# Performance work log

Measured on AMD Instinct MI355X. Metric: run time of the kernel, lower is better.

## Reference

```python
"""Two layers of a hybrid decoder trunk with three parallel causal token mixers.

Each layer: x_n = RMSNorm(x); one combined input projection of x_n feeds
  A) short gated convolution  y = B * conv3(C * u)
  B) stick-breaking attention (sigmoid breaks, log-space stick products, strictly causal, no positions)
  C) differential attention (two softmax maps, learned lambda, QK-norm + rotary, per-head sub-norm)
each with a SiLU output gate, projected to D_MODEL, merged by per-channel sigmoid gates,
then one output projection added to the residual; then a gated per-layer input embedding is added.
Inputs: x (BATCH, SEQ, D_MODEL), p (DEPTH, BATCH, SEQ, 256), per-layer weights stacked on DEPTH.
Output: (BATCH, SEQ, D_MODEL).
"""
import math
import jax, jax.numpy as jnp
from jax import lax


D_MODEL = 1024
BATCH = 4
SEQ = 8192
DEPTH = 2

PLE_DIM = 256
N_BRANCH = 3
CONV_DIM = 512
CONV_WIDTH = 3
SB_HEADS = 8
SB_HEAD_DIM = 64
DIFF_HEADS = 4
DIFF_HEAD_DIM = 64
DIFF_V_DIM = 2 * DIFF_HEAD_DIM
ROPE_THETA = 10000.0
Q_BLOCK = 128
EPS = 1e-6
IN_SIZES = (CONV_DIM, CONV_DIM, CONV_DIM, CONV_DIM,
            SB_HEADS * SB_HEAD_DIM, SB_HEADS * SB_HEAD_DIM, SB_HEADS * SB_HEAD_DIM, SB_HEADS * SB_HEAD_DIM,
            DIFF_HEADS * 2 * DIFF_HEAD_DIM, DIFF_HEADS * 2 * DIFF_HEAD_DIM,
            DIFF_HEADS * DIFF_V_DIM, DIFF_HEADS * DIFF_V_DIM,
            N_BRANCH * D_MODEL)
IN_W = sum(IN_SIZES)


def _rmsnorm(x, w):
    xf = x.astype(jnp.float32)
    y = xf * lax.rsqrt(jnp.mean(xf * xf, axis=-1, keepdims=True) + EPS)
    return (y * w.astype(jnp.float32)).astype(x.dtype)


def _split_points():
    pts, acc = [], 0
    for s in IN_SIZES[:-1]:
        acc += s
        pts.append(acc)
    return pts


def _rope_tables(seq, dim, dtype):
    pos = jnp.arange(seq, dtype=jnp.float32)
    inv = 1.0 / (ROPE_THETA ** (jnp.arange(0, dim, 2, dtype=jnp.float32) / dim))
    ang = pos[:, None] * inv[None, :]
    return jnp.cos(ang).astype(dtype), jnp.sin(ang).astype(dtype)


def _rope(x, cos, sin):
    half = x.shape[-1] // 2
    x1, x2 = x[..., :half], x[..., half:]
    return jnp.concatenate([x1 * cos - x2 * sin, x1 * sin + x2 * cos], axis=-1)


def _causal_conv(v, w):
    width, seq = w.shape[0], v.shape[1]
    vp = jnp.pad(v, ((0, 0), (width - 1, 0), (0, 0)))
    out = w[0] * vp[:, 0:seq]
    for j in range(1, width):
        out = out + w[j] * vp[:, j:j + seq]
    return out


def _to_blocks(q):
    lead, s, d = q.shape[:-2], q.shape[-2], q.shape[-1]
    qb = q.reshape(*lead, s // Q_BLOCK, Q_BLOCK, d)
    return jnp.moveaxis(qb, -3, 0)


def _from_blocks(o):
    o = jnp.moveaxis(o, 0, -3)
    return o.reshape(*o.shape[:-3], o.shape[-3] * o.shape[-2], o.shape[-1])


def _stick_breaking_attention(q, k, v):
    seq = k.shape[-2]
    scale = q.shape[-1] ** -0.5
    kpos = jnp.arange(seq)

    def block(args):
        qi, bi = args
        z = jnp.einsum('bhqd,bhkd->bhqk', qi, k).astype(jnp.float32) * scale
        qpos = bi * Q_BLOCK + jnp.arange(Q_BLOCK)
        past = kpos[None, :] < qpos[:, None]
        log_keep = jnp.where(past, jax.nn.log_sigmoid(-z), 0.0)
        later = lax.cumsum(log_keep, axis=3, reverse=True) - log_keep
        weights = jnp.where(past, jnp.exp(jax.nn.log_sigmoid(z) + later), 0.0)
        return jnp.einsum('bhqk,bhkd->bhqd', weights.astype(v.dtype), v)

    out = lax.map(block, (_to_blocks(q), jnp.arange(seq // Q_BLOCK)))
    return _from_blocks(out)


def _diff_attention(q, k, v, lam):
    seq = k.shape[-2]
    scale = q.shape[-1] ** -0.5
    kpos = jnp.arange(seq)

    def block(args):
        qi, bi = args
        s = jnp.einsum('bhcqd,bhckd->bhcqk', qi, k).astype(jnp.float32) * scale
        qpos = bi * Q_BLOCK + jnp.arange(Q_BLOCK)
        causal = kpos[None, :] <= qpos[:, None]
        pr = jax.nn.softmax(jnp.where(causal, s, -jnp.inf), axis=-1)
        attn = pr[:, :, 0] - lam * pr[:, :, 1]
        return jnp.einsum('bhqk,bhkv->bhqv', attn.astype(v.dtype), v)

    out = lax.map(block, (_to_blocks(q), jnp.arange(seq // Q_BLOCK)))
    return _from_blocks(out)


def setup_inputs(seed: int = 0) -> dict:
    key = jax.random.key(seed)
    ks = jax.random.split(key, 20)

    def nrm(k, shape, scale):
        return jax.random.normal(k, shape, jnp.float32) * scale

    return {
        'x': nrm(ks[0], (BATCH, SEQ, D_MODEL), 1.0),
        'p': nrm(ks[1], (DEPTH, BATCH, SEQ, PLE_DIM), 1.0),
        'norm_w': 1.0 + nrm(ks[2], (DEPTH, D_MODEL), 0.05),
        'w_in': nrm(ks[3], (DEPTH, D_MODEL, IN_W), D_MODEL ** -0.5),
        'b_gate': nrm(ks[4], (DEPTH, N_BRANCH * D_MODEL), 0.01),
        'conv_w': nrm(ks[5], (DEPTH, CONV_WIDTH, CONV_DIM), CONV_WIDTH ** -0.5),
        'diff_q_norm': 1.0 + nrm(ks[6], (DEPTH, DIFF_HEAD_DIM), 0.05),
        'diff_k_norm': 1.0 + nrm(ks[7], (DEPTH, DIFF_HEAD_DIM), 0.05),
        'lam_q1': nrm(ks[8], (DEPTH, DIFF_HEAD_DIM), 0.1),
        'lam_k1': nrm(ks[9], (DEPTH, DIFF_HEAD_DIM), 0.1),
        'lam_q2': nrm(ks[10], (DEPTH, DIFF_HEAD_DIM), 0.1),
        'lam_k2': nrm(ks[11], (DEPTH, DIFF_HEAD_DIM), 0.1),
        'diff_subln': 1.0 + nrm(ks[12], (DEPTH, DIFF_V_DIM), 0.05),
        'w_out_conv': nrm(ks[13], (DEPTH, CONV_DIM, D_MODEL), CONV_DIM ** -0.5),
        'w_out_sb': nrm(ks[14], (DEPTH, SB_HEADS * SB_HEAD_DIM, D_MODEL), (SB_HEADS * SB_HEAD_DIM) ** -0.5),
        'w_out_diff': nrm(ks[15], (DEPTH, DIFF_HEADS * DIFF_V_DIM, D_MODEL), (DIFF_HEADS * DIFF_V_DIM) ** -0.5),
        'w_out': nrm(ks[16], (DEPTH, D_MODEL, D_MODEL), D_MODEL ** -0.5),
        'ple_norm': 1.0 + nrm(ks[17], (DEPTH, D_MODEL), 0.05),
        'w_ple_gate': nrm(ks[18], (DEPTH, D_MODEL, D_MODEL), D_MODEL ** -0.5),
        'w_ple': nrm(ks[19], (DEPTH, PLE_DIM, D_MODEL), PLE_DIM ** -0.5),
    }


def reference(x, p, norm_w, w_in, b_gate, conv_w, diff_q_norm, diff_k_norm,
              lam_q1, lam_k1, lam_q2, lam_k2, diff_subln, w_out_conv, w_out_sb,
              w_out_diff, w_out, ple_norm, w_ple_gate, w_ple):
    b, s, _ = x.shape
    cos, sin = _rope_tables(s, DIFF_HEAD_DIM, x.dtype)
    pts = _split_points()
    for i in range(DEPTH):
        xn = _rmsnorm(x, norm_w[i])
        proj = xn @ w_in[i]
        (c_b, c_c, c_u, c_z, s_q, s_k, s_v, s_z,
         d_q, d_k, d_v, d_z, g_logits) = jnp.split(proj, pts, axis=-1)

        y_a = c_b * _causal_conv(c_c * c_u, conv_w[i])
        y_a = (y_a * jax.nn.silu(c_z)) @ w_out_conv[i]

        def heads_sb(t):
            return t.reshape(b, s, SB_HEADS, SB_HEAD_DIM).transpose(0, 2, 1, 3)
        o_b = _stick_breaking_attention(heads_sb(s_q), heads_sb(s_k), heads_sb(s_v))
        o_b = o_b.transpose(0, 2, 1, 3).reshape(b, s, SB_HEADS * SB_HEAD_DIM)
        y_b = (o_b * jax.nn.silu(s_z)) @ w_out_sb[i]

        lam_init = 0.8 - 0.6 * math.exp(-0.3 * i)
        lam = (jnp.exp(jnp.sum(lam_q1[i].astype(jnp.float32) * lam_k1[i].astype(jnp.float32)))
               - jnp.exp(jnp.sum(lam_q2[i].astype(jnp.float32) * lam_k2[i].astype(jnp.float32)))
               + lam_init)
        qd = d_q.reshape(b, s, DIFF_HEADS, 2, DIFF_HEAD_DIM).transpose(0, 2, 3, 1, 4)
        kd = d_k.reshape(b, s, DIFF_HEADS, 2, DIFF_HEAD_DIM).transpose(0, 2, 3, 1, 4)
        qd = _rope(_rmsnorm(qd, diff_q_norm[i]), cos, sin)
        kd = _rope(_rmsnorm(kd, diff_k_norm[i]), cos, sin)
        vd = d_v.reshape(b, s, DIFF_HEADS, DIFF_V_DIM).transpose(0, 2, 1, 3)
        o_c = _diff_attention(qd, kd, vd, lam)
        o_c = _rmsnorm(o_c, diff_subln[i]) * (1.0 - lam_init)
        o_c = o_c.transpose(0, 2, 1, 3).reshape(b, s, DIFF_HEADS * DIFF_V_DIM)
        y_c = (o_c * jax.nn.silu(d_z)) @ w_out_diff[i]

        g = jax.nn.sigmoid(g_logits + b_gate[i]).reshape(b, s, N_BRANCH, D_MODEL)
        h = g[:, :, 0] * y_a + g[:, :, 1] * y_b + g[:, :, 2] * y_c
        x = x + h @ w_out[i]

        pg = jax.nn.sigmoid(_rmsnorm(x, ple_norm[i]) @ w_ple_gate[i])
        x = x + pg * (p[i] @ w_ple[i])
    return x
```

## Files before the change

### kernel.hip

```cpp
#include <hip/hip_runtime.h>
#include <hip/hip_cooperative_groups.h>
#include <cstdio>
#include <cstdint>
namespace cg = cooperative_groups;

#ifndef MK_MULTI
#define MK_MULTI 0
#endif
#ifndef PROBE_DUP
#define PROBE_DUP -1
#endif

typedef unsigned short bf16_t;
typedef short bf16x8 __attribute__((ext_vector_type(8)));
typedef float f32x16 __attribute__((ext_vector_type(16)));
typedef float f32x4 __attribute__((ext_vector_type(4)));
typedef float f32x2 __attribute__((ext_vector_type(2)));
typedef unsigned u32x4 __attribute__((ext_vector_type(4)));
typedef unsigned u32x2 __attribute__((ext_vector_type(2)));
typedef __bf16 bf2_t __attribute__((ext_vector_type(2)));
#define DI __device__ __forceinline__
#define MFMA(a, b, c) __builtin_amdgcn_mfma_f32_32x32x16_bf16((a), (b), (c), 0, 0, 0)

constexpr int kB = 4, kS = 8192, kT = kB * kS;
// ... 38 lines not shown
    u32x4 b = {pk2(v[8], v[9]), pk2(v[10], v[11]), pk2(v[12], v[13]), pk2(v[14], v[15])};
    *(u32x4*)dst = a; *(u32x4*)(dst + 8) = b;
}
DI f32x16 zero16() { f32x16 z; for (int i = 0; i < 16; ++i) z[i] = 0.f; return z; }
DI f32x16 splat16(float v) { f32x16 z; for (int i = 0; i < 16; ++i) z[i] = v; return z; }

typedef __attribute__((address_space(3))) void* lds_ptr_t;
#define MFMA16(a, b, c) __builtin_amdgcn_mfma_f32_16x16x32_bf16((a), (b), (c), 0, 0, 0)
DI int lds_byte(int r, int c) { const int st = (r >> 4) * 2 + (c >> 5), rr = r & 15, cc = c & 31, ob = rr * 64 + cc * 2; return st * 1024 + (ob ^ (((ob >> 9) & 1) << 5)); }
DI void stage_rc(int b, int& R, int& C) { const int st = b / 1024, sb = b % 1024, swz = sb ^ (((sb >> 9) & 1) << 5); R = (st >> 1) * 16 + swz / 64; C = (st & 1) * 32 + (swz % 64) / 2; }

DI void gemm8(f32x4 (&acc)[2][2][4][2], const bf16_t* __restrict__ Rm, const bf16_t* __restrict__ Cm, int K, char* shm) {
    constexpr int HT2 = 128 * 64 * 2;
    const int t = tid(), wid = t >> 6, lane = t & 63, wr = wid >> 2, wc = wid & 3, fr = lane & 15, fq = lane >> 4;
#define SA(b, hh) (shm + ((b) * 2 + (hh)) * HT2)
#define SB(b, hh) (shm + (4 + (b) * 2 + (hh)) * HT2)
    int gofs[2];
#pragma unroll
    for (int i = 0; i < 2; ++i) { int r_, c_; stage_rc(t * 16 + i * 8192, r_, c_); gofs[i] = r_ * K + c_; }
    const int wb = wid * 1024;
#define STAGE(P, BASE, br, kt) do { const bf16_t* g_ = (BASE) + (size_t)(br) * K + (size_t)(kt) * 64; \
        _Pragma("unroll") for (int i_ = 0; i_ < 2; ++i_) \
            __builtin_amdgcn_global_load_lds((const unsigned*)(g_ + gofs[i_]), (lds_ptr_t)((P) + wb + i_ * 8192), 16, 0, 0); } while (0)
#define LDA(dst, b, hh) _Pragma("unroll") for (int m = 0; m < 4; ++m) _Pragma("unroll") for (int k = 0; k < 2; ++k) \
        dst[m][k] = *(const bf16x8*)(SA(b, hh) + lds_byte(wr * 64 + m * 16 + fr, k * 32 + fq * 8))
#define LDB(dst, b, hh) _Pragma("unroll") for (int n = 0; n < 2; ++n) _Pragma("unroll") for (int k = 0; k < 2; ++k) \
        dst[n][k] = *(const bf16x8*)(SB(b, hh) + lds_byte(wc * 32 + n * 16 + fr, k * 32 + fq * 8))
#define MMA(ai, bj, At_, Bt_) do { __builtin_amdgcn_s_setprio(1); \
        _Pragma("unroll") for (int m = 0; m < 4; ++m) _Pragma("unroll") for (int n = 0; n < 2; ++n) _Pragma("unroll") for (int k = 0; k < 2; ++k) \
            acc[ai][bj][m][n] = MFMA16(At_[m][k], Bt_[n][k], acc[ai][bj][m][n]); \
        __builtin_amdgcn_s_setprio(0); } while (0)
#define WAIT_V(n) asm volatile("s_waitcnt vmcnt(" #n ")" ::: "memory")
#define WAIT_L(n) asm volatile("s_waitcnt lgkmcnt(" #n ")" ::: "memory")
#define BAR __builtin_amdgcn_s_barrier()
#define SCHED __builtin_amdgcn_sched_barrier(0)
#pragma unroll
    for (int a_ = 0; a_ < 2; ++a_)
#pragma unroll
        for (int b_ = 0; b_ < 2; ++b_)
#pragma unroll
            for (int m = 0; m < 4; ++m) { acc[a_][b_][m][0] = (f32x4){0.f, 0.f, 0.f, 0.f}; acc[a_][b_][m][1] = (f32x4){0.f, 0.f, 0.f, 0.f}; }
    bf16x8 At[4][2], B0[2][2], B1[2][2];
    const int nt = K >> 6;
    STAGE(SB(0, 0), Cm, 0, 0); STAGE(SA(0, 0), Rm, 0, 0);
    STAGE(SB(0, 1), Cm, 128, 0); STAGE(SA(0, 1), Rm, 128, 0);
    if (wr == 1) BAR;
    WAIT_V(4); BAR;
    STAGE(SB(1, 0), Cm, 0, 1); STAGE(SA(1, 0), Rm, 0, 1); STAGE(SB(1, 1), Cm, 128, 1);
    WAIT_V(6); BAR;
    for (int tt = 0; tt < nt - 2; tt += 2) {
        LDB(B0, 0, 0); SCHED; LDA(At, 0, 0); STAGE(SA(1, 1), Rm, 128, tt + 1);
        WAIT_L(8); BAR; WAIT_L(0); MMA(0, 0, At, B0); BAR; SCHED;
        LDB(B1, 0, 1); STAGE(SB(0, 0), Cm, 0, tt + 2);
        BAR; WAIT_L(0); MMA(0, 1, At, B1); BAR;
        LDA(At, 0, 1); STAGE(SA(0, 0), Rm, 0, tt + 2);
        BAR; WAIT_L(0); MMA(1, 0, At, B0); BAR; SCHED;
        STAGE(SB(0, 1), Cm, 128, tt + 2);
        WAIT_V(6); BAR; MMA(1, 1, At, B1); BAR;
        LDB(B0, 1, 0); SCHED; LDA(At, 1, 0); STAGE(SA(0, 1), Rm, 128, tt + 2);
        WAIT_L(8); BAR; WAIT_L(0); MMA(0, 0, At, B0); BAR; SCHED;
        LDB(B1, 1, 1); STAGE(SB(1, 0), Cm, 0, tt + 3);
        BAR; WAIT_L(0); MMA(0, 1, At, B1); BAR;
        LDA(At, 1, 1); STAGE(SA(1, 0), Rm, 0, tt + 3);
        BAR; WAIT_L(0); MMA(1, 0, At, B0); BAR; SCHED;
        STAGE(SB(1, 1), Cm, 128, tt + 3);
        WAIT_V(6); BAR; MMA(1, 1, At, B1); BAR;
    }
    { LDB(B0, 0, 0); LDA(At, 0, 0); STAGE(SA(1, 1), Rm, 128, nt - 1);
      BAR; WAIT_L(0); MMA(0, 0, At, B0); BAR;
      LDB(B1, 0, 1); BAR; WAIT_L(0); MMA(0, 1, At, B1); BAR;
      LDA(At, 0, 1); WAIT_V(4); BAR; WAIT_L(0); MMA(1, 0, At, B0); MMA(1, 1, At, B1); BAR; }
    { LDB(B0, 1, 0); LDA(At, 1, 0); WAIT_V(2); BAR; WAIT_L(0); MMA(0, 0, At, B0); BAR;
      LDB(B1, 1, 1); WAIT_V(0); BAR; WAIT_L(0); MMA(0, 1, At, B1); BAR;
      LDA(At, 1, 1); BAR; WAIT_L(0); MMA(1, 0, At, B0); MMA(1, 1, At, B1); BAR; }
    if (wr == 0) BAR;
#undef SA
#undef SB
#undef STAGE
#undef LDA
#undef LDB
#undef MMA
}

template <class Hook>
DI void gemm8_cat3(f32x4 (&acc)[2][2][4][2], const bf16_t* R0, const bf16_t* R1, const bf16_t* R2, const bf16_t* C0, const bf16_t* C1, const bf16_t* C2, char* shm, Hook hook) {
    constexpr int K = 512;
    constexpr int HT2 = 128 * 64 * 2;
    const int t = tid(), wid = t >> 6, lane = t & 63, wr = wid >> 2, wc = wid & 3, fr = lane & 15, fq = lane >> 4;
#define SA(b, hh) (shm + ((b) * 2 + (hh)) * HT2)
#define SB(b, hh) (shm + (4 + (b) * 2 + (hh)) * HT2)
    int gofs[2];
#pragma unroll
    for (int i = 0; i < 2; ++i) { int r_, c_; stage_rc(t * 16 + i * 8192, r_, c_); gofs[i] = r_ * K + c_; }
    const int wb = wid * 1024;
#define STAGE(P, BASE, br, kt) do { const int sg_ = (kt) >> 3; const bf16_t* g_ = (sg_ == 0 ? BASE##0 : sg_ == 1 ? BASE##1 : BASE##2) + (size_t)(br) * K + (size_t)((kt) & 7) * 64; \
        _Pragma("unroll") for (int i_ = 0; i_ < 2; ++i_) \
            __builtin_amdgcn_global_load_lds((const unsigned*)(g_ + gofs[i_]), (lds_ptr_t)((P) + wb + i_ * 8192), 16, 0, 0); } while (0)
#define LDA(dst, b, hh) _Pragma("unroll") for (int m = 0; m < 4; ++m) _Pragma("unroll") for (int k = 0; k < 2; ++k) \
        dst[m][k] = *(const bf16x8*)(SA(b, hh) + lds_byte(wr * 64 + m * 16 + fr, k * 32 + fq * 8))
#define LDB(dst, b, hh) _Pragma("unroll") for (int n = 0; n < 2; ++n) _Pragma("unroll") for (int k = 0; k < 2; ++k) \
        dst[n][k] = *(const bf16x8*)(SB(b, hh) + lds_byte(wc * 32 + n * 16 + fr, k * 32 + fq * 8))
#define MMA(ai, bj, At_, Bt_) do { __builtin_amdgcn_s_setprio(1); \
        _Pragma("unroll") for (int m = 0; m < 4; ++m) _Pragma("unroll") for (int n = 0; n < 2; ++n) _Pragma("unroll") for (int k = 0; k < 2; ++k) \
            acc[ai][bj][m][n] = MFMA16(At_[m][k], Bt_[n][k], acc[ai][bj][m][n]); \
        __builtin_amdgcn_s_setprio(0); } while (0)
#define WAIT_V(n) asm volatile("s_waitcnt vmcnt(" #n ")" ::: "memory")
#define WAIT_L(n) asm volatile("s_waitcnt lgkmcnt(" #n ")" ::: "memory")
#define BAR __builtin_amdgcn_s_barrier()
#define SCHED __builtin_amdgcn_sched_barrier(0)
#pragma unroll
    for (int a_ = 0; a_ < 2; ++a_)
#pragma unroll
        for (int b_ = 0; b_ < 2; ++b_)
#pragma unroll
            for (int m = 0; m < 4; ++m) { acc[a_][b_][m][0] = (f32x4){0.f, 0.f, 0.f, 0.f}; acc[a_][b_][m][1] = (f32x4){0.f, 0.f, 0.f, 0.f}; }
    bf16x8 At[4][2], B0[2][2], B1[2][2];
    const int nt = 24;
    STAGE(SB(0, 0), C, 0, 0); STAGE(SA(0, 0), R, 0, 0);
    STAGE(SB(0, 1), C, 128, 0); STAGE(SA(0, 1), R, 128, 0);
    if (wr == 1) BAR;
    WAIT_V(4); BAR;
    STAGE(SB(1, 0), C, 0, 1); STAGE(SA(1, 0), R, 0, 1); STAGE(SB(1, 1), C, 128, 1);
    WAIT_V(6); BAR;
#pragma unroll 1
    for (int tt = 0; tt < 8; tt += 2) {
        LDB(B0, 0, 0); SCHED; LDA(At, 0, 0); STAGE(SA(1, 1), R, 128, tt + 1);
        WAIT_L(8); BAR; WAIT_L(0); MMA(0, 0, At, B0); BAR; SCHED;
        LDB(B1, 0, 1); STAGE(SB(0, 0), C, 0, tt + 2);
        BAR; WAIT_L(0); MMA(0, 1, At, B1); BAR;
        LDA(At, 0, 1); STAGE(SA(0, 0), R, 0, tt + 2);
        BAR; WAIT_L(0); MMA(1, 0, At, B0); BAR; SCHED;
        STAGE(SB(0, 1), C, 128, tt + 2);
        WAIT_V(6); BAR; MMA(1, 1, At, B1); BAR;
        LDB(B0, 1, 0); SCHED; LDA(At, 1, 0); STAGE(SA(0, 1), R, 128, tt + 2);
        WAIT_L(8); BAR; WAIT_L(0); MMA(0, 0, At, B0); BAR; SCHED;
        LDB(B1, 1, 1); STAGE(SB(1, 0), C, 0, tt + 3);
        BAR; WAIT_L(0); MMA(0, 1, At, B1); BAR;
        LDA(At, 1, 1); STAGE(SA(1, 0), R, 0, tt + 3);
        BAR; WAIT_L(0); MMA(1, 0, At, B0); BAR; SCHED;
        STAGE(SB(1, 1), C, 128, tt + 3);
        WAIT_V(6); BAR; MMA(1, 1, At, B1); BAR;
    }
    hook(0);
#pragma unroll 1
    for (int tt = 8; tt < 16; tt += 2) {
        LDB(B0, 0, 0); SCHED; LDA(At, 0, 0); STAGE(SA(1, 1), R, 128, tt + 1);
        WAIT_L(8); BAR; WAIT_L(0); MMA(0, 0, At, B0); BAR; SCHED;
        LDB(B1, 0, 1); STAGE(SB(0, 0), C, 0, tt + 2);
        BAR; WAIT_L(0); MMA(0, 1, At, B1); BAR;
        LDA(At, 0, 1); STAGE(SA(0, 0), R, 0, tt + 2);
        BAR; WAIT_L(0); MMA(1, 0, At, B0); BAR; SCHED;
        STAGE(SB(0, 1), C, 128, tt + 2);
        WAIT_V(6); BAR; MMA(1, 1, At, B1); BAR;
        LDB(B0, 1, 0); SCHED; LDA(At, 1, 0); STAGE(SA(0, 1), R, 128, tt + 2);
        WAIT_L(8); BAR; WAIT_L(0); MMA(0, 0, At, B0); BAR; SCHED;
        LDB(B1, 1, 1); STAGE(SB(1, 0), C, 0, tt + 3);
        BAR; WAIT_L(0); MMA(0, 1, At, B1); BAR;
        LDA(At, 1, 1); STAGE(SA(1, 0), R, 0, tt + 3);
        BAR; WAIT_L(0); MMA(1, 0, At, B0); BAR; SCHED;
        STAGE(SB(1, 1), C, 128, tt + 3);
        WAIT_V(6); BAR; MMA(1, 1, At, B1); BAR;
    }
    hook(1);
#pragma unroll 1
    for (int tt = 16; tt < nt - 2; tt += 2) {
        LDB(B0, 0, 0); SCHED; LDA(At, 0, 0); STAGE(SA(1, 1), R, 128, tt + 1);
        WAIT_L(8); BAR; WAIT_L(0); MMA(0, 0, At, B0); BAR; SCHED;
        LDB(B1, 0, 1); STAGE(SB(0, 0), C, 0, tt + 2);
        BAR; WAIT_L(0); MMA(0, 1, At, B1); BAR;
        LDA(At, 0, 1); STAGE(SA(0, 0), R, 0, tt + 2);
        BAR; WAIT_L(0); MMA(1, 0, At, B0); BAR; SCHED;
        STAGE(SB(0, 1), C, 128, tt + 2);
        WAIT_V(6); BAR; MMA(1, 1, At, B1); BAR;
        LDB(B0, 1, 0); SCHED; LDA(At, 1, 0); STAGE(SA(0, 1), R, 128, tt + 2);
        WAIT_L(8); BAR; WAIT_L(0); MMA(0, 0, At, B0); BAR; SCHED;
        LDB(B1, 1, 1); STAGE(SB(1, 0), C, 0, tt + 3);
        BAR; WAIT_L(0); MMA(0, 1, At, B1); BAR;
        LDA(At, 1, 1); STAGE(SA(1, 0), R, 0, tt + 3);
        BAR; WAIT_L(0); MMA(1, 0, At, B0); BAR; SCHED;
        STAGE(SB(1, 1), C, 128, tt + 3);
        WAIT_V(6); BAR; MMA(1, 1, At, B1); BAR;
    }
    { LDB(B0, 0, 0); LDA(At, 0, 0); STAGE(SA(1, 1), R, 128, nt - 1);
      BAR; WAIT_L(0); MMA(0, 0, At, B0); BAR;
      LDB(B1, 0, 1); BAR; WAIT_L(0); MMA(0, 1, At, B1); BAR;
      LDA(At, 0, 1); WAIT_V(4); BAR; WAIT_L(0); MMA(1, 0, At, B0); MMA(1, 1, At, B1); BAR; }
    { LDB(B0, 1, 0); LDA(At, 1, 0); WAIT_V(2); BAR; WAIT_L(0); MMA(0, 0, At, B0); BAR;
      LDB(B1, 1, 1); WAIT_V(0); BAR; WAIT_L(0); MMA(0, 1, At, B1); BAR;
      LDA(At, 1, 1); BAR; WAIT_L(0); MMA(1, 0, At, B0); MMA(1, 1, At, B1); BAR; }
    if (wr == 0) BAR;
#undef SA
#undef SB
#undef STAGE
#undef LDA
#undef LDB
#undef MMA
}

DI void grp16(const f32x4 (&acc)[2][2][4][2], int ai, int bj, int nn, float sc, float (&lo)[8], float (&hi)[8]) {
#pragma unroll
    for (int j = 0; j < 4; ++j) {
        lo[j] = acc[ai][bj][0][nn][j] * sc; lo[4 + j] = acc[ai][bj][1][nn][j] * sc;
        hi[j] = acc[ai][bj][2][nn][j] * sc; hi[4 + j] = acc[ai][bj][3][nn][j] * sc;
    }
}
DI void st8(bf16_t* dst, const float (&v)[8]) { u32x4 o = {pk2(v[0], v[1]), pk2(v[2], v[3]), pk2(v[4], v[5]), pk2(v[6], v[7])}; *(u32x4*)dst = o; }

DI void tile_map(int t, int& mt, int& nt) {
    const int round = t >> 8, b = t & 255, x = b & 7, j = b >> 3;
    const int rg = round & 1, cgp = round >> 1;
    mt = 64 * rg + 8 * x + (j & 7); nt = 4 * cgp + (j >> 3);
}

DI void tile_rstd(const float* __restrict__ ssq, int m0, char* lds) {
    __syncthreads();
    const int t = tid();
    if (t < 256) {
        const f32x4* p = (const f32x4*)(ssq + (size_t)(m0 + t) * 16);
        const f32x4 a = p[0], b = p[1], c = p[2], d = p[3];
        const float sm = ((a[0] + a[1]) + (a[2] + a[3])) + ((b[0] + b[1]) + (b[2] + b[3])) + ((c[0] + c[1]) + (c[2] + c[3])) + ((d[0] + d[1]) + (d[2] + d[3]));
        ((float*)(lds + LDS_RS))[t] = __builtin_amdgcn_rsqf(sm * (1.f / 1024.f) + kEps);
    }
}

DI int v2logical(int v) { const int m = (v >> 4) & 3, fq = (v >> 2) & 3, j = v & 3; return (v & ~63) + 32 * (m >> 1) + 8 * fq + 4 * (m & 1) + j; }
DI int inproj_actual(int L) {
    if (L < 1024) { const int i = L >> 8, w = L & 255; return (w < 128 ? 512 : 1024) + 128 * i + (w & 127); }
    if (L < 2048) { L -= 1024; const int i = L >> 8, w = L & 255; return (w < 128 ? 0 : 1536) + 128 * i + (w & 127); }
    return L;
}

DI void convert_job(const float* __restrict__ src, int ld, int K, int Nv, int mode, int coloff, const float* __restrict__ rowscale,
                    bf16_t* __restrict__ dst, char* lds) {
    float (*tl)[65] = (float (*)[65])lds;
    const int t = tid();
    const int tiles_k = K >> 6, tiles_v = Nv >> 6;
    for (int tile = blockIdx.x; tile < tiles_k * tiles_v; tile += gridDim.x) {
        const int tk = tile % tiles_k, tv = tile / tiles_k, k0 = tk * 64, v0 = tv * 64;
        {
            const int v = t & 63, kk = t >> 6;
            int L = v2logical(v0 + v);
            if (mode) { const int g = (v0 + v) >= 2048 ? ((v0 + v) - 2048) >> 9 : -1; if (g == 2 || g == 6) L = v0 + v; }
            const int col = mode ? inproj_actual(L) : coloff + L;
#pragma unroll
            for (int i = 0; i < 8; ++i) {
                const int k = kk + 8 * i;
                float xv = src[(size_t)(k0 + k) * ld + col];
                if (rowscale) xv *= rowscale[k0 + k];
                tl[k][v] = xv;
            }
        }
        __syncthreads();
        {
            const int vv = t >> 3, kc = t & 7;
            u32x4 o;
            o[0] = pk2(tl[8 * kc + 0][vv], tl[8 * kc + 1][vv]); o[1] = pk2(tl[8 * kc + 2][vv], tl[8 * kc + 3][vv]);
            o[2] = pk2(tl[8 * kc + 4][vv], tl[8 * kc + 5][vv]); o[3] = pk2(tl[8 * kc + 6][vv], tl[8 * kc + 7][vv]);
            *(u32x4*)(dst + (size_t)(v0 + vv) * K + k0 + 8 * kc) = o;
        }
        __syncthreads();
    }
}

DI void rope_tables(const Params& P) {
    float* ct = (float*)(P.ws + OFF_COS); float* sn = (float*)(P.ws + OFF_SIN);
    for (int idx = blockIdx.x * 512 + tid(); idx < kS * 32; idx += gridDim.x * 512) {
        const int pos = idx >> 5, i = idx & 31;
        const float inv = fexp2(-(float)i * (13.287712379549449f / 32.f));
        const float ang = (float)pos * inv;
        const double rev = (double)ang * 0.15915494309189535;
        const float fr = (float)(rev - floor(rev));
        ct[idx] = __builtin_amdgcn_cosf(fr); sn[idx] = __builtin_amdgcn_sinf(fr);
    }
}

DI void x_to_bf16_ssq(const float* __restrict__ src, bf16_t* __restrict__ dst, float* __restrict__ ssq) {
    const int lane = tid() & 63, wave = tid() >> 6;
    for (int row = blockIdx.x * 8 + wave; row < kT; row += gridDim.x * 8) {
        const f32x4* r = (const f32x4*)(src + (size_t)row * 1024);
        f32x4 v[4]; float ss = 0.f;
#pragma unroll
// ... 346 lines not shown
            __builtin_amdgcn_global_load_lds((const unsigned*)(vgs + (kt - 1) * 64), (lds_ptr_t)(st2 + 8192), 16, 0, 0);
        }
        __builtin_amdgcn_sched_barrier(0);
        if (!done && kt * 64 < q0 + 31) {
            f32x16 Z[2];
#pragma unroll
            for (int kb = 0; kb < 2; ++kb) {
                Z[kb] = zero16();
#pragma unroll
                for (int ks = 0; ks < 4; ++ks) {
                    const bf16x8 kf = *(const bf16x8*)(st + (32 * kb + l31) * 128 + (((2 * ks + h) ^ f) << 4));
                    Z[kb] = MFMA(kf, qf[ks], Z[kb]);
                }
            }
            const bool diag = kt * 64 + 63 >= q0;
            float run = R;
#pragma unroll
            for (int kb = 1; kb >= 0; --kb) {
                float Lv[16];
                if (diag) {
#pragma unroll
                    for (int i = 0; i < 16; ++i) {
                        const float z = Z[kb][i];
                        const float sp = fmaxf(z, 0.f) + flog2(1.f + fexp2(-fabsf(z)));
                        const int key = kt * 64 + 32 * kb + (i & 3) + 8 * (i >> 2) + 4 * h;
                        const bool past = key < qpos;
                        Lv[i] = past ? -sp : 0.f;
                        Z[kb][i] = past ? z : -1e30f;
                    }
                } else {
#pragma unroll
                    for (int i = 0; i < 16; ++i) {
                        const float z = Z[kb][i];
                        Lv[i] = -(fmaxf(z, 0.f) + flog2(1.f + fexp2(-fabsf(z))));
                    }
                }
                float cs[4], ps[4];
#pragma unroll
                for (int g = 0; g < 4; ++g) { cs[g] = (Lv[4 * g] + Lv[4 * g + 1]) + (Lv[4 * g + 2] + Lv[4 * g + 3]); ps[g] = __shfl_xor(cs[g], 32); }
#pragma unroll
                for (int g = 3; g >= 0; --g) {
                    const float off = run + (h == 0 ? ps[g] : 0.f);
                    const float l3 = off, l2 = l3 + Lv[4 * g + 3], l1 = l2 + Lv[4 * g + 2], l0 = l1 + Lv[4 * g + 1];
                    Z[kb][4 * g + 3] = fexp2(Z[kb][4 * g + 3] + Lv[4 * g + 3] + l3);
                    Z[kb][4 * g + 2] = fexp2(Z[kb][4 * g + 2] + Lv[4 * g + 2] + l2);
                    Z[kb][4 * g + 1] = fexp2(Z[kb][4 * g + 1] + Lv[4 * g + 1] + l1);
                    Z[kb][4 * g + 0] = fexp2(Z[kb][4 * g + 0] + Lv[4 * g + 0] + l0);
                    run += cs[g] + ps[g];
                }
            }
            R = run;
            bf16x8 pf[4];
            pf[0] = pack8(Z[0], 0); pf[1] = pack8(Z[0], 1); pf[2] = pack8(Z[1], 0); pf[3] = pack8(Z[1], 1);
#pragma unroll
            for (int s = 0; s < 4; ++s)
#pragma unroll
                for (int db = 0; db < 2; ++db) {
                    const bf16x8 vf = *(const bf16x8*)(st + 8192 + (32 * db + l31) * 128 + (((2 * s + h) ^ f) << 4));
                    O[db] = MFMA(vf, pf[s], O[db]);
                }
            done = __all(R < kSbExit) != 0;
        }
        if (lane == 0) flags[(it & 1) * 8 + w] = done ? 1 : 0;
        asm volatile("s_waitcnt vmcnt(0)" ::: "memory");
        __syncthreads();
        int alld = 1;
#pragma unroll
        for (int i = 0; i < 8; ++i) alld &= flags[(it & 1) * 8 + i];
        if (alld) break;
    }
#pragma unroll
    for (int db = 0; db < 2; ++db)
#pragma unroll
        for (int q4 = 0; q4 < 4; ++q4) {
            const int dv = 32 * db + 8 * q4 + 4 * h;
            const u32x2 z2 = *(const u32x2*)(sz + tokq * 512 + hd * 64 + dv);
            u32x2 o = {pk2(O[db][4 * q4] * bf_lo(z2[0]), O[db][4 * q4 + 1] * bf_hi(z2[0])), pk2(O[db][4 * q4 + 2] * bf_lo(z2[1]), O[db][4 * q4 + 3] * bf_hi(z2[1]))};
            *(u32x2*)(sq + tokq * 512 + hd * 64 + dv) = o;
        }
    __syncthreads();
}

DI void attn_phase(const Params& P, int layer, char* lds) {
    conv_pass(P, layer);
    const int lane = tid() & 63;
    float a1 = P.lq1[layer * 64 + lane] * P.lk1[layer * 64 + lane], a2 = P.lq2[layer * 64 + lane] * P.lk2[layer * 64 + lane];
    float mq = fabsf(P.dqn[layer * 64 + lane]), mk = fabsf(P.dkn[layer * 64 + lane]);
#pragma unroll
    for (int o = 32; o >= 1; o >>= 1) { a1 += __shfl_xor(a1, o); a2 += __shfl_xor(a2, o); mq = fmaxf(mq, __shfl_xor(mq, o)); mk = fmaxf(mk, __shfl_xor(mk, o)); }
    const float lam_init = 0.8f - 0.6f * __expf(-0.3f * (float)layer);
    const float lam = __expf(a1) - __expf(a2) + lam_init;
    const float negM2 = -(8.f * mq * mk * kLog2e);
    for (int i = blockIdx.x; i < 256; i += gridDim.x) {
        const int x = i & 7, j = i >> 3, bh = x * 2 + (j >> 4), pr = j & 15;
#pragma unroll 1
        for (int e = 0; e < 2; ++e) diff_item(P, layer, bh >> 2, bh & 3, e ? pr : 31 - pr, lam, 1.f - lam_init, negM2, lds);
    }
    for (int i = blockIdx.x; i < 1024; i += gridDim.x) {
        const int x = i & 7, j = i >> 3, bh = x * 4 + (j >> 5), qt = j & 31;
        sb_item(P, bh >> 3, bh & 7, qt, lds);
    }
}

DI unsigned q8(float g) { return (unsigned)(g * 255.f + 0.5f); }
DI unsigned q8f(float g) { const unsigned q = (unsigned)(g * 255.f + 0.5f); return q > 1u ? q : 1u; }
DI unsigned q8fx4(float a, float b, float c, float d) { return q8f(a) | (q8f(b) << 8) | (q8f(c) << 16) | (q8f(d) << 24); }
DI unsigned q8x4(float a, float b, float c, float d) { return q8(a) | (q8(b) << 8) | (q8(c) << 16) | (q8(d) << 24); }
DI float dq8(unsigned w, int k) { return (float)((w >> (8 * k)) & 255u) * (1.f / 255.f); }
DI u32x4* gate_slot(const Params& P, int tile, int j, int g8) { return (u32x4*)slotp(P, SL_SK) + ((size_t)(tile * 3 + j) * 8 + g8) * 512 + tid(); }

DI void gate_epilogue(const Params& P, int layer, int j, const f32x4 (&acc)[2][2][4][2], int tile, int n0, const char* lds) {
    LANE_DECODE; (void)lane;
    const float* rsl = (const float*)(lds + LDS_RS);
#pragma unroll
    for (int ai = 0; ai < 2; ++ai) {
        const int col = n0 + ai * 128 + wr * 64 + 8 * fq;
        const float* bg = P.b_gate + layer * 3072 + j * 1024 + col;
        const f32x4 b0 = *(const f32x4*)bg, b1 = *(const f32x4*)(bg + 4), b2 = *(const f32x4*)(bg + 32), b3 = *(const f32x4*)(bg + 36);
#pragma unroll
        for (int bj = 0; bj < 2; ++bj)
#pragma unroll
            for (int nn = 0; nn < 2; ++nn) {
                const int rl = bj * 128 + wc * 32 + nn * 16 + fr;
                float lo[8], hi[8];
                grp16(acc, ai, bj, nn, rsl[rl], lo, hi);
#pragma unroll
                for (int i = 0; i < 4; ++i) { lo[i] = sigm(lo[i] + b0[i]); lo[4 + i] = sigm(lo[4 + i] + b1[i]); hi[i] = sigm(hi[i] + b2[i]); hi[4 + i] = sigm(hi[4 + i] + b3[i]); }
                u32x4 o = {q8fx4(lo[0], lo[1], lo[2], lo[3]), q8fx4(lo[4], lo[5], lo[6], lo[7]), q8fx4(hi[0], hi[1], hi[2], hi[3]), q8fx4(hi[4], hi[5], hi[6], hi[7])};
                *gate_slot(P, tile, j, ai * 4 + bj * 2 + nn) = o;
                __builtin_amdgcn_sched_barrier(0);
            }
    }
}

DI void merge_scale(const Params& P, int tile, int seg, f32x4 (&acc)[2][2][4][2]) {
#pragma unroll
    for (int g8 = 0; g8 < 8; ++g8) {
        const int ai = g8 >> 2, bj = (g8 >> 1) & 1, nn = g8 & 1;
        const u32x4 ga = *gate_slot(P, tile, seg, g8), gb = *gate_slot(P, tile, seg + 1, g8);
#pragma unroll
        for (int e = 0; e < 8; ++e) {
            const float rl = (float)((ga[e >> 2] >> (8 * (e & 3))) & 255u) * frcp((float)((gb[e >> 2] >> (8 * (e & 3))) & 255u));
            const float rh = (float)((ga[2 + (e >> 2)] >> (8 * (e & 3))) & 255u) * frcp((float)((gb[2 + (e >> 2)] >> (8 * (e & 3))) & 255u));
            acc[ai][bj][e >> 2][nn][e & 3] *= rl;
            acc[ai][bj][2 + (e >> 2)][nn][e & 3] *= rh;
        }
        __builtin_amdgcn_sched_barrier(0);
    }
}

DI void merge_final(const Params& P, int tile, bf16_t* __restrict__ hb, const f32x4 (&acc)[2][2][4][2], int m0, int n0) {
    LANE_DECODE; (void)lane;
#pragma unroll
    for (int ai = 0; ai < 2; ++ai)
#pragma unroll
        for (int bj = 0; bj < 2; ++bj)
#pragma unroll
            for (int nn = 0; nn < 2; ++nn) {
                const size_t tok = (size_t)m0 + bj * 128 + wc * 32 + nn * 16 + fr;
                const int col = n0 + ai * 128 + wr * 64 + 8 * fq;
                float lo[8], hi[8];
                grp16(acc, ai, bj, nn, 1.f, lo, hi);
                const u32x4 gq = *gate_slot(P, tile, 2, ai * 4 + bj * 2 + nn);
#pragma unroll
                for (int e = 0; e < 8; ++e) { lo[e] *= dq8(gq[e >> 2], e & 3); hi[e] *= dq8(gq[2 + (e >> 2)], e & 3); }
                bf16_t* hp = hb + tok * 1024 + col;
                st8(hp, lo); st8(hp + 32, hi);
                __builtin_amdgcn_sched_barrier(0);
            }
}

DI void merge_phase(const Params& P, int layer, char* lds) {
    const bf16_t* xb = (const bf16_t*)(P.ws + ((layer & 1) ? OFF_HB : OFF_XN));
    bf16_t* hb = (bf16_t*)(P.ws + ((layer & 1) ? OFF_XN : OFF_HB));
    const float* ssq = (const float*)(P.ws + OFF_SSQA);
    for (int t = blockIdx.x; t < 128 * 4; t += gridDim.x) {
        int mt, nt; tile_map(t, mt, nt);
        const int m0 = mt * 256, n0 = nt * 256;
        tile_rstd(ssq, m0, lds);
        f32x4 acc[2][2][4][2];
#pragma unroll 1
        for (int j = 0; j < 3; ++j) {
            gemm8(acc, wtp(P, layer, W_G) + (size_t)(j * 1024 + n0) * 1024, xb + (size_t)m0 * 1024, 1024, lds);
            __syncthreads();
            gate_epilogue(P, layer, j, acc, t, n0, lds);
        }
        gemm8_cat3(acc, wtp(P, layer, W_OC) + (size_t)n0 * 512, wtp(P, layer, W_OSB) + (size_t)n0 * 512, wtp(P, layer, W_OD) + (size_t)n0 * 512,
                   slotp(P, SL_BZ) + (size_t)m0 * 512, slotp(P, SL_SQ) + (size_t)m0 * 512, slotp(P, SL_DQ) + (size_t)m0 * 512, lds,
                   [&](int seg) { merge_scale(P, t, seg, acc); });
        merge_final(P, t, hb, acc, m0, n0);
    }
    p_to_bf16(P.p + (size_t)layer * kT * 256, slotp(P, SL_CU));
}

template <bool XBF, bool WF32>
DI void resid_epilogue(const float* __restrict__ xs, const bf16_t* __restrict__ xsb, float* __restrict__ out, bf16_t* __restrict__ xbn, float* __restrict__ ssq,
                       const f32x4 (&acc)[2][2][4][2], int m0, int n0, int nt, bool wxb = true) {
    LANE_DECODE; (void)lane;
#pragma unroll
    for (int bj = 0; bj < 2; ++bj)
#pragma unroll
        for (int nn = 0; nn < 2; ++nn) {
            const size_t tok = (size_t)m0 + bj * 128 + wc * 32 + nn * 16 + fr;
            float ss = 0.f;
#pragma unroll
            for (int ai = 0; ai < 2; ++ai) {
                float lo[8], hi[8];
                grp16(acc, ai, bj, nn, 1.f, lo, hi);
                const size_t o = tok * 1024 + n0 + ai * 128 + wr * 64 + 8 * fq;
                if (XBF) {
                    const u32x4 xl = *(const u32x4*)(xsb + o), xh = *(const u32x4*)(xsb + o + 32);
#pragma unroll
                    for (int j = 0; j < 4; ++j) { lo[2 * j] += bf_lo(xl[j]); lo[2 * j + 1] += bf_hi(xl[j]); hi[2 * j] += bf_lo(xh[j]); hi[2 * j + 1] += bf_hi(xh[j]); }
                } else {
#pragma unroll
                    for (int q4 = 0; q4 < 2; ++q4) {
                        const f32x4 xl = *(const f32x4*)(xs + o + 4 * q4), xh = *(const f32x4*)(xs + o + 32 + 4 * q4);
#pragma unroll
                        for (int j = 0; j < 4; ++j) { lo[4 * q4 + j] += xl[j]; hi[4 * q4 + j] += xh[j]; }
                    }
                }
#pragma unroll
                for (int i = 0; i < 8; ++i) ss += lo[i] * lo[i] + hi[i] * hi[i];
                if (WF32) {
#pragma unroll
                    for (int q4 = 0; q4 < 2; ++q4) {
                        *(f32x4*)(out + o + 4 * q4) = (f32x4){lo[4 * q4], lo[4 * q4 + 1], lo[4 * q4 + 2], lo[4 * q4 + 3]};
                        *(f32x4*)(out + o + 32 + 4 * q4) = (f32x4){hi[4 * q4], hi[4 * q4 + 1], hi[4 * q4 + 2], hi[4 * q4 + 3]};
                    }
                }
                if (wxb) { st8(xbn + o, lo); st8(xbn + o + 32, hi); }
            }
            ss += __shfl_xor(ss, 16); ss += __shfl_xor(ss, 32);
            if (wxb && fq < 2) ssq[tok * 16 + 4 * nt + 2 * fq + wr] = fq == 0 ? ss : 0.f;
            __builtin_amdgcn_sched_barrier(0);
        }
}

DI void wout_phase(const Params& P, int layer, char* lds) {
    const bf16_t* hb = (const bf16_t*)(P.ws + ((layer & 1) ? OFF_XN : OFF_HB));
    bf16_t* xb2 = (bf16_t*)(P.ws + ((layer & 1) ? OFF_HB : OFF_XN));
    const float* xs = layer == 0 ? P.x : P.out;
    for (int t = blockIdx.x; t < 128 * 4; t += gridDim.x) {
        int mt, nt; tile_map(t, mt, nt);
        const int m0 = mt * 256, n0 = nt * 256;
        f32x4 acc[2][2][4][2];
        gemm8(acc, wtp(P, layer, W_OUT) + (size_t)n0 * 1024, hb + (size_t)m0 * 1024, 1024, lds);
        resid_epilogue<false, false>(xs, nullptr, nullptr, xb2, (float*)(P.ws + OFF_SSQB), acc, m0, n0, nt);
    }
}

DI u32x4* ple_slot(const Params& P, int tile, int g8) { return (u32x4*)slotp(P, SL_SQ) + ((size_t)tile * 8 + g8) * 512 + tid(); }

DI void ple_gate_store(const Params& P, const f32x4 (&acc)[2][2][4][2], int tile, const char* lds) {
    LANE_DECODE; (void)lane; (void)wr; (void)fq;
    const float* rsl = (const float*)(lds + LDS_RS);
#pragma unroll
    for (int ai = 0; ai < 2; ++ai)
#pragma unroll
        for (int bj = 0; bj < 2; ++bj)
#pragma unroll
            for (int nn = 0; nn < 2; ++nn) {
                float lo[8], hi[8];
                grp16(acc, ai, bj, nn, rsl[bj * 128 + wc * 32 + nn * 16 + fr], lo, hi);
#pragma unroll
                for (int i = 0; i < 8; ++i) { lo[i] = sigm(lo[i]); hi[i] = sigm(hi[i]); }
                u32x4 o = {q8x4(lo[0], lo[1], lo[2], lo[3]), q8x4(lo[4], lo[5], lo[6], lo[7]), q8x4(hi[0], hi[1], hi[2], hi[3]), q8x4(hi[4], hi[5], hi[6], hi[7])};
                *ple_slot(P, tile, ai * 4 + bj * 2 + nn) = o;
                __builtin_amdgcn_sched_barrier(0);
            }
}

DI void ple_gate_apply(const Params& P, f32x4 (&acc)[2][2][4][2], int tile) {
// ... 174 lines not shown
```

Before: 3.363 ms.

## Replace cat3 merge GEMM with per-branch GEMMs and read-modify-write accumulation

The single concatenated K=1536 merge GEMM, which rescaled accumulators by gate ratios between segments, is replaced by three separate K=512 GEMMs, one per branch. Each is followed by an epilogue that multiplies by that branch's quantized gate and adds into the bf16 output buffer through a read-modify-write. Separately, the conv pass is moved before or after the attention items depending on block index, to stagger the load across blocks. This drops the gate-ratio rescaling and its zero-gate clamp, but adds two extra global read-modify-writes of the output tile and repeated bf16 rounding of the partial sums.

New measurement: 3.352 ms. About the same (-0.3%).

```diff
diff --git a/kernel.hip b/kernel.hip
--- a/kernel.hip
+++ b/kernel.hip
@@ -144,121 +144,6 @@
 #undef MMA
 }
 
-template <class Hook>
-DI void gemm8_cat3(f32x4 (&acc)[2][2][4][2], const bf16_t* R0, const bf16_t* R1, const bf16_t* R2, const bf16_t* C0, const bf16_t* C1, const bf16_t* C2, char* shm, Hook hook) {
-    constexpr int K = 512;
-    constexpr int HT2 = 128 * 64 * 2;
-    const int t = tid(), wid = t >> 6, lane = t & 63, wr = wid >> 2, wc = wid & 3, fr = lane & 15, fq = lane >> 4;
-#define SA(b, hh) (shm + ((b) * 2 + (hh)) * HT2)
-#define SB(b, hh) (shm + (4 + (b) * 2 + (hh)) * HT2)
-    int gofs[2];
-#pragma unroll
-    for (int i = 0; i < 2; ++i) { int r_, c_; stage_rc(t * 16 + i * 8192, r_, c_); gofs[i] = r_ * K + c_; }
-    const int wb = wid * 1024;
-#define STAGE(P, BASE, br, kt) do { const int sg_ = (kt) >> 3; const bf16_t* g_ = (sg_ == 0 ? BASE##0 : sg_ == 1 ? BASE##1 : BASE##2) + (size_t)(br) * K + (size_t)((kt) & 7) * 64; \
-        _Pragma("unroll") for (int i_ = 0; i_ < 2; ++i_) \
-            __builtin_amdgcn_global_load_lds((const unsigned*)(g_ + gofs[i_]), (lds_ptr_t)((P) + wb + i_ * 8192), 16, 0, 0); } while (0)
-#define LDA(dst, b, hh) _Pragma("unroll") for (int m = 0; m < 4; ++m) _Pragma("unroll") for (int k = 0; k < 2; ++k) \
-        dst[m][k] = *(const bf16x8*)(SA(b, hh) + lds_byte(wr * 64 + m * 16 + fr, k * 32 + fq * 8))
-#define LDB(dst, b, hh) _Pragma("unroll") for (int n = 0; n < 2; ++n) _Pragma("unroll") for (int k = 0; k < 2; ++k) \
-        dst[n][k] = *(const bf16x8*)(SB(b, hh) + lds_byte(wc * 32 + n * 16 + fr, k * 32 + fq * 8))
-#define MMA(ai, bj, At_, Bt_) do { __builtin_amdgcn_s_setprio(1); \
-        _Pragma("unroll") for (int m = 0; m < 4; ++m) _Pragma("unroll") for (int n = 0; n < 2; ++n) _Pragma("unroll") for (int k = 0; k < 2; ++k) \
-            acc[ai][bj][m][n] = MFMA16(At_[m][k], Bt_[n][k], acc[ai][bj][m][n]); \
-        __builtin_amdgcn_s_setprio(0); } while (0)
-#define WAIT_V(n) asm volatile("s_waitcnt vmcnt(" #n ")" ::: "memory")
-#define WAIT_L(n) asm volatile("s_waitcnt lgkmcnt(" #n ")" ::: "memory")
-#define BAR __builtin_amdgcn_s_barrier()
-#define SCHED __builtin_amdgcn_sched_barrier(0)
-#pragma unroll
-    for (int a_ = 0; a_ < 2; ++a_)
-#pragma unroll
-        for (int b_ = 0; b_ < 2; ++b_)
-#pragma unroll
-            for (int m = 0; m < 4; ++m) { acc[a_][b_][m][0] = (f32x4){0.f, 0.f, 0.f, 0.f}; acc[a_][b_][m][1] = (f32x4){0.f, 0.f, 0.f, 0.f}; }
-    bf16x8 At[4][2], B0[2][2], B1[2][2];
-    const int nt = 24;
-    STAGE(SB(0, 0), C, 0, 0); STAGE(SA(0, 0), R, 0, 0);
-    STAGE(SB(0, 1), C, 128, 0); STAGE(SA(0, 1), R, 128, 0);
-    if (wr == 1) BAR;
-    WAIT_V(4); BAR;
-    STAGE(SB(1, 0), C, 0, 1); STAGE(SA(1, 0), R, 0, 1); STAGE(SB(1, 1), C, 128, 1);
-    WAIT_V(6); BAR;
-#pragma unroll 1
-    for (int tt = 0; tt < 8; tt += 2) {
-        LDB(B0, 0, 0); SCHED; LDA(At, 0, 0); STAGE(SA(1, 1), R, 128, tt + 1);
-        WAIT_L(8); BAR; WAIT_L(0); MMA(0, 0, At, B0); BAR; SCHED;
-        LDB(B1, 0, 1); STAGE(SB(0, 0), C, 0, tt + 2);
-        BAR; WAIT_L(0); MMA(0, 1, At, B1); BAR;
-        LDA(At, 0, 1); STAGE(SA(0, 0), R, 0, tt + 2);
-        BAR; WAIT_L(0); MMA(1, 0, At, B0); BAR; SCHED;
-        STAGE(SB(0, 1), C, 128, tt + 2);
-        WAIT_V(6); BAR; MMA(1, 1, At, B1); BAR;
-        LDB(B0, 1, 0); SCHED; LDA(At, 1, 0); STAGE(SA(0, 1), R, 128, tt + 2);
-        WAIT_L(8); BAR; WAIT_L(0); MMA(0, 0, At, B0); BAR; SCHED;
-        LDB(B1, 1, 1); STAGE(SB(1, 0), C, 0, tt + 3);
-        BAR; WAIT_L(0); MMA(0, 1, At, B1); BAR;
-        LDA(At, 1, 1); STAGE(SA(1, 0), R, 0, tt + 3);
-        BAR; WAIT_L(0); MMA(1, 0, At, B0); BAR; SCHED;
-        STAGE(SB(1, 1), C, 128, tt + 3);
-        WAIT_V(6); BAR; MMA(1, 1, At, B1); BAR;
-    }
-    hook(0);
-#pragma unroll 1
-    for (int tt = 8; tt < 16; tt += 2) {
-        LDB(B0, 0, 0); SCHED; LDA(At, 0, 0); STAGE(SA(1, 1), R, 128, tt + 1);
-        WAIT_L(8); BAR; WAIT_L(0); MMA(0, 0, At, B0); BAR; SCHED;
-        LDB(B1, 0, 1); STAGE(SB(0, 0), C, 0, tt + 2);
-        BAR; WAIT_L(0); MMA(0, 1, At, B1); BAR;
-        LDA(At, 0, 1); STAGE(SA(0, 0), R, 0, tt + 2);
-        BAR; WAIT_L(0); MMA(1, 0, At, B0); BAR; SCHED;
-        STAGE(SB(0, 1), C, 128, tt + 2);
-        WAIT_V(6); BAR; MMA(1, 1, At, B1); BAR;
-        LDB(B0, 1, 0); SCHED; LDA(At, 1, 0); STAGE(SA(0, 1), R, 128, tt + 2);
-        WAIT_L(8); BAR; WAIT_L(0); MMA(0, 0, At, B0); BAR; SCHED;
-        LDB(B1, 1, 1); STAGE(SB(1, 0), C, 0, tt + 3);
-        BAR; WAIT_L(0); MMA(0, 1, At, B1); BAR;
-        LDA(At, 1, 1); STAGE(SA(1, 0), R, 0, tt + 3);
-        BAR; WAIT_L(0); MMA(1, 0, At, B0); BAR; SCHED;
-        STAGE(SB(1, 1), C, 128, tt + 3);
-        WAIT_V(6); BAR; MMA(1, 1, At, B1); BAR;
-    }
-    hook(1);
-#pragma unroll 1
-    for (int tt = 16; tt < nt - 2; tt += 2) {
-        LDB(B0, 0, 0); SCHED; LDA(At, 0, 0); STAGE(SA(1, 1), R, 128, tt + 1);
-        WAIT_L(8); BAR; WAIT_L(0); MMA(0, 0, At, B0); BAR; SCHED;
-        LDB(B1, 0, 1); STAGE(SB(0, 0), C, 0, tt + 2);
-        BAR; WAIT_L(0); MMA(0, 1, At, B1); BAR;
-        LDA(At, 0, 1); STAGE(SA(0, 0), R, 0, tt + 2);
-        BAR; WAIT_L(0); MMA(1, 0, At, B0); BAR; SCHED;
-        STAGE(SB(0, 1), C, 128, tt + 2);
-        WAIT_V(6); BAR; MMA(1, 1, At, B1); BAR;
-        LDB(B0, 1, 0); SCHED; LDA(At, 1, 0); STAGE(SA(0, 1), R, 128, tt + 2);
-        WAIT_L(8); BAR; WAIT_L(0); MMA(0, 0, At, B0); BAR; SCHED;
-        LDB(B1, 1, 1); STAGE(SB(1, 0), C, 0, tt + 3);
-        BAR; WAIT_L(0); MMA(0, 1, At, B1); BAR;
-        LDA(At, 1, 1); STAGE(SA(1, 0), R, 0, tt + 3);
-        BAR; WAIT_L(0); MMA(1, 0, At, B0); BAR; SCHED;
-        STAGE(SB(1, 1), C, 128, tt + 3);
-        WAIT_V(6); BAR; MMA(1, 1, At, B1); BAR;
-    }
-    { LDB(B0, 0, 0); LDA(At, 0, 0); STAGE(SA(1, 1), R, 128, nt - 1);
-      BAR; WAIT_L(0); MMA(0, 0, At, B0); BAR;
-      LDB(B1, 0, 1); BAR; WAIT_L(0); MMA(0, 1, At, B1); BAR;
-      LDA(At, 0, 1); WAIT_V(4); BAR; WAIT_L(0); MMA(1, 0, At, B0); MMA(1, 1, At, B1); BAR; }
-    { LDB(B0, 1, 0); LDA(At, 1, 0); WAIT_V(2); BAR; WAIT_L(0); MMA(0, 0, At, B0); BAR;
-      LDB(B1, 1, 1); WAIT_V(0); BAR; WAIT_L(0); MMA(0, 1, At, B1); BAR;
-      LDA(At, 1, 1); BAR; WAIT_L(0); MMA(1, 0, At, B0); MMA(1, 1, At, B1); BAR; }
-    if (wr == 0) BAR;
-#undef SA
-#undef SB
-#undef STAGE
-#undef LDA
-#undef LDB
-#undef MMA
-}
-
 DI void grp16(const f32x4 (&acc)[2][2][4][2], int ai, int bj, int nn, float sc, float (&lo)[8], float (&hi)[8]) {
 #pragma unroll
     for (int j = 0; j < 4; ++j) {
@@ -771,7 +656,8 @@
 }
 
 DI void attn_phase(const Params& P, int layer, char* lds) {
-    conv_pass(P, layer);
+    const bool conv_first = (blockIdx.x >> 3) & 1;
+    if (conv_first) conv_pass(P, layer);
     const int lane = tid() & 63;
     float a1 = P.lq1[layer * 64 + lane] * P.lk1[layer * 64 + lane], a2 = P.lq2[layer * 64 + lane] * P.lk2[layer * 64 + lane];
     float mq = fabsf(P.dqn[layer * 64 + lane]), mk = fabsf(P.dkn[layer * 64 + lane]);
@@ -789,11 +675,10 @@
         const int x = i & 7, j = i >> 3, bh = x * 4 + (j >> 5), qt = j & 31;
         sb_item(P, bh >> 3, bh & 7, qt, lds);
     }
+    if (!conv_first) conv_pass(P, layer);
 }
 
 DI unsigned q8(float g) { return (unsigned)(g * 255.f + 0.5f); }
-DI unsigned q8f(float g) { const unsigned q = (unsigned)(g * 255.f + 0.5f); return q > 1u ? q : 1u; }
-DI unsigned q8fx4(float a, float b, float c, float d) { return q8f(a) | (q8f(b) << 8) | (q8f(c) << 16) | (q8f(d) << 24); }
 DI unsigned q8x4(float a, float b, float c, float d) { return q8(a) | (q8(b) << 8) | (q8(c) << 16) | (q8(d) << 24); }
 DI float dq8(unsigned w, int k) { return (float)((w >> (8 * k)) & 255u) * (1.f / 255.f); }
 DI u32x4* gate_slot(const Params& P, int tile, int j, int g8) { return (u32x4*)slotp(P, SL_SK) + ((size_t)(tile * 3 + j) * 8 + g8) * 512 + tid(); }
@@ -815,30 +700,14 @@
                 grp16(acc, ai, bj, nn, rsl[rl], lo, hi);
 #pragma unroll
                 for (int i = 0; i < 4; ++i) { lo[i] = sigm(lo[i] + b0[i]); lo[4 + i] = sigm(lo[4 + i] + b1[i]); hi[i] = sigm(hi[i] + b2[i]); hi[4 + i] = sigm(hi[4 + i] + b3[i]); }
-                u32x4 o = {q8fx4(lo[0], lo[1], lo[2], lo[3]), q8fx4(lo[4], lo[5], lo[6], lo[7]), q8fx4(hi[0], hi[1], hi[2], hi[3]), q8fx4(hi[4], hi[5], hi[6], hi[7])};
+                u32x4 o = {q8x4(lo[0], lo[1], lo[2], lo[3]), q8x4(lo[4], lo[5], lo[6], lo[7]), q8x4(hi[0], hi[1], hi[2], hi[3]), q8x4(hi[4], hi[5], hi[6], hi[7])};
                 *gate_slot(P, tile, j, ai * 4 + bj * 2 + nn) = o;
                 __builtin_amdgcn_sched_barrier(0);
             }
     }
 }
 
-DI void merge_scale(const Params& P, int tile, int seg, f32x4 (&acc)[2][2][4][2]) {
-#pragma unroll
-    for (int g8 = 0; g8 < 8; ++g8) {
-        const int ai = g8 >> 2, bj = (g8 >> 1) & 1, nn = g8 & 1;
-        const u32x4 ga = *gate_slot(P, tile, seg, g8), gb = *gate_slot(P, tile, seg + 1, g8);
-#pragma unroll
-        for (int e = 0; e < 8; ++e) {
-            const float rl = (float)((ga[e >> 2] >> (8 * (e & 3))) & 255u) * frcp((float)((gb[e >> 2] >> (8 * (e & 3))) & 255u));
-            const float rh = (float)((ga[2 + (e >> 2)] >> (8 * (e & 3))) & 255u) * frcp((float)((gb[2 + (e >> 2)] >> (8 * (e & 3))) & 255u));
-            acc[ai][bj][e >> 2][nn][e & 3] *= rl;
-            acc[ai][bj][2 + (e >> 2)][nn][e & 3] *= rh;
-        }
-        __builtin_amdgcn_sched_barrier(0);
-    }
-}
-
-DI void merge_final(const Params& P, int tile, bf16_t* __restrict__ hb, const f32x4 (&acc)[2][2][4][2], int m0, int n0) {
+DI void y_epilogue(const Params& P, int j, bf16_t* __restrict__ hb, const f32x4 (&acc)[2][2][4][2], int tile, int m0, int n0) {
     LANE_DECODE; (void)lane;
 #pragma unroll
     for (int ai = 0; ai < 2; ++ai)
@@ -850,11 +719,17 @@
                 const int col = n0 + ai * 128 + wr * 64 + 8 * fq;
                 float lo[8], hi[8];
                 grp16(acc, ai, bj, nn, 1.f, lo, hi);
-                const u32x4 gq = *gate_slot(P, tile, 2, ai * 4 + bj * 2 + nn);
-#pragma unroll
-                for (int e = 0; e < 8; ++e) { lo[e] *= dq8(gq[e >> 2], e & 3); hi[e] *= dq8(gq[2 + (e >> 2)], e & 3); }
+                const u32x4 gq = *gate_slot(P, tile, j, ai * 4 + bj * 2 + nn);
                 bf16_t* hp = hb + tok * 1024 + col;
-                st8(hp, lo); st8(hp + 32, hi);
+                u32x4 h0 = {0u, 0u, 0u, 0u}, h1 = {0u, 0u, 0u, 0u};
+                if (j > 0) { h0 = *(const u32x4*)hp; h1 = *(const u32x4*)(hp + 32); }
+                u32x4 o0, o1;
+#pragma unroll
+                for (int i = 0; i < 4; ++i) {
+                    o0[i] = pk2(bf_lo(h0[i]) + dq8(gq[i >> 1], 2 * (i & 1)) * lo[2 * i], bf_hi(h0[i]) + dq8(gq[i >> 1], 2 * (i & 1) + 1) * lo[2 * i + 1]);
+                    o1[i] = pk2(bf_lo(h1[i]) + dq8(gq[2 + (i >> 1)], 2 * (i & 1)) * hi[2 * i], bf_hi(h1[i]) + dq8(gq[2 + (i >> 1)], 2 * (i & 1) + 1) * hi[2 * i + 1]);
+                }
+                *(u32x4*)hp = o0; *(u32x4*)(hp + 32) = o1;
                 __builtin_amdgcn_sched_barrier(0);
             }
 }
@@ -867,17 +742,17 @@
         int mt, nt; tile_map(t, mt, nt);
         const int m0 = mt * 256, n0 = nt * 256;
         tile_rstd(ssq, m0, lds);
-        f32x4 acc[2][2][4][2];
 #pragma unroll 1
         for (int j = 0; j < 3; ++j) {
+            f32x4 acc[2][2][4][2];
             gemm8(acc, wtp(P, layer, W_G) + (size_t)(j * 1024 + n0) * 1024, xb + (size_t)m0 * 1024, 1024, lds);
             __syncthreads();
             gate_epilogue(P, layer, j, acc, t, n0, lds);
-        }
-        gemm8_cat3(acc, wtp(P, layer, W_OC) + (size_t)n0 * 512, wtp(P, layer, W_OSB) + (size_t)n0 * 512, wtp(P, layer, W_OD) + (size_t)n0 * 512,
-                   slotp(P, SL_BZ) + (size_t)m0 * 512, slotp(P, SL_SQ) + (size_t)m0 * 512, slotp(P, SL_DQ) + (size_t)m0 * 512, lds,
-                   [&](int seg) { merge_scale(P, t, seg, acc); });
-        merge_final(P, t, hb, acc, m0, n0);
+            const bf16_t* Aj = slotp(P, j == 0 ? SL_BZ : (j == 1 ? SL_SQ : SL_DQ));
+            const bf16_t* Wj = wtp(P, layer, j == 0 ? W_OC : (j == 1 ? W_OSB : W_OD));
+            gemm8(acc, Wj + (size_t)n0 * 512, Aj + (size_t)m0 * 512, 512, lds);
+            y_epilogue(P, j, hb, acc, t, m0, n0);
+        }
     }
     p_to_bf16(P.p + (size_t)layer * kT * 256, slotp(P, SL_CU));
 }
```
